# Kernel tuning notes

Hardware: AMD Instinct MI355X
Metric: run time of the kernel (lower is better)

Reference implementation:

```python
"""Hybrid streaming-encoder layer: parallel multi-scale causal pooling mixer and chunked gated linear attention (GLA), both Mamba-style SiLU-gated, merged by per-channel sigmoid gates (Griffin-style), with adaLN conditioning and RMSNorm.

Inputs:  x (BATCH, SEQ, D_MODEL) float32, c (BATCH, D_MODEL) float32, per-layer parameters stacked over DEPTH.
Output:  y (BATCH, SEQ, D_MODEL).
"""
import jax, jax.numpy as jnp
from jax import lax
import numpy as np

D_MODEL = 1024
BATCH = 8
SEQ = 4096
DEPTH = 1

CHUNK = 64
EPS = 1e-6

POOL_WIDTH = D_MODEL
POOL_WINDOWS = (2, 4, 8, 16)
POOL_GROUPS = len(POOL_WINDOWS)
POOL_GROUP_DIM = POOL_WIDTH // POOL_GROUPS

GLA_HEADS = 4
GLA_KEY_DIM = D_MODEL // 2
GLA_VAL_DIM = D_MODEL
GLA_HEAD_K = GLA_KEY_DIM // GLA_HEADS
GLA_HEAD_V = GLA_VAL_DIM // GLA_HEADS
GLA_GATE_RANK = 16
GLA_GATE_NORMALIZER = 16.0

SPLITS = (
    POOL_WIDTH,
    POOL_WIDTH,
    GLA_KEY_DIM,
    GLA_KEY_DIM,
    GLA_VAL_DIM,
    GLA_VAL_DIM,
    GLA_GATE_RANK,
    D_MODEL,
    D_MODEL,
)
IN_WIDTH = sum(SPLITS)
SPLIT_POINTS = tuple(int(v) for v in np.cumsum(SPLITS)[:-1])


def rmsnorm(x, gain):
    xf = x.astype(jnp.float32)
    y = xf * lax.rsqrt(jnp.mean(xf * xf, axis=-1, keepdims=True) + EPS)
    return (y * gain.astype(jnp.float32)).astype(x.dtype)


def causal_multiscale_pool(u):
    """u: (B,S,POOL_WIDTH) -> trailing-window mean minus token, (B,S,G,Cg)."""
    B, S, _ = u.shape
    ug = u.reshape(B, S, POOL_GROUPS, POOL_GROUP_DIM).astype(jnp.float32)
    cs = jnp.cumsum(ug, axis=1)
    t = jnp.arange(1, S + 1, dtype=jnp.float32)
    outs = []
    for gi, w in enumerate(POOL_WINDOWS):
        csg = cs[:, :, gi]
        prev = jnp.pad(csg, ((0, 0), (w, 0), (0, 0)))[:, :S]
        cnt = jnp.minimum(t, float(w))[None, :, None]
        outs.append((csg - prev) / cnt)
    mean = jnp.stack(outs, axis=2)
    return (mean - ug).astype(u.dtype)


def gla_chunked(q, k, v, log_a):
    """Causal GLA. q,k,log_a: (B,S,H,dk); v: (B,S,H,dv) -> (B,S,H,dv).
    S_t = diag(a_t) S_{t-1} + k_t^T v_t ; o_t = q_t S_t, computed chunkwise."""
    B, S, H, dk = q.shape
    dv = v.shape[-1]
    N = S // CHUNK

    def to_chunks(t):
        return t.reshape(B, N, CHUNK, H, -1).transpose(0, 3, 1, 2, 4)

    qc = to_chunks(q.astype(jnp.float32)) * (dk ** -0.5)
    kc = to_chunks(k.astype(jnp.float32))
    vc = to_chunks(v.astype(jnp.float32))
    gc = to_chunks(log_a.astype(jnp.float32))
    b = jnp.cumsum(gc, axis=3)
    b_last = b[:, :, :, -1:, :]
    q_dec = qc * jnp.exp(b)
    k_inv = kc * jnp.exp(-b)
    k_to_end = kc * jnp.exp(b_last - b)
    decay_chunk = jnp.exp(b_last[:, :, :, 0, :])

    mask = jnp.tril(jnp.ones((CHUNK, CHUNK), dtype=bool))
    scores = jnp.einsum('bhnid,bhnjd->bhnij', q_dec, k_inv)
    scores = jnp.where(mask, scores, 0.0)
    o_intra = jnp.einsum('bhnij,bhnjv->bhniv', scores, vc)

    def step(state, inp):
        q_n, k_n, v_n, dec_n = inp
        o_n = jnp.einsum('bhid,bhdv->bhiv', q_n, state)
        state = state * dec_n[..., None] + jnp.einsum('bhjd,bhjv->bhdv', k_n, v_n)
        return state, o_n

    xs = (q_dec.transpose(2, 0, 1, 3, 4), k_to_end.transpose(2, 0, 1, 3, 4),
          vc.transpose(2, 0, 1, 3, 4), decay_chunk.transpose(2, 0, 1, 3))
    s0 = jnp.zeros((B, H, dk, dv), jnp.float32)
    _, o_inter = lax.scan(step, s0, xs)
    o = o_intra + o_inter.transpose(1, 2, 0, 3, 4)
    return o.transpose(0, 2, 3, 1, 4).reshape(B, S, H, dv).astype(q.dtype)


def hybrid_layer(x, c, g_norm, w_ada, b_ada, w_in, w_pool_group, pool_scale,
                 w_alpha_up, b_alpha, g_gla_head, w_pool_out, w_gla_out, w_out):
    B, S, D = x.shape
    mod = jax.nn.silu(c) @ w_ada + b_ada
    shift, scale, gate = jnp.split(mod, 3, axis=-1)
    h = rmsnorm(x, g_norm) * (1.0 + scale[:, None]) + shift[:, None]

    z = h @ w_in
    (pv, pg, q, k, v, gg, a_low, mg_pool, mg_gla) = jnp.split(z, SPLIT_POINTS, axis=-1)

    pooled = causal_multiscale_pool(pv)
    mixed = jnp.einsum('bsgc,gcd->bsgd', pooled, w_pool_group).reshape(B, S, POOL_WIDTH)
    y_pool = mixed * pool_scale * jax.nn.silu(pg)

    log_a = jax.nn.log_sigmoid((a_low @ w_alpha_up + b_alpha).astype(jnp.float32)) / GLA_GATE_NORMALIZER
    o = gla_chunked(q.reshape(B, S, GLA_HEADS, GLA_HEAD_K),
                    k.reshape(B, S, GLA_HEADS, GLA_HEAD_K),
                    v.reshape(B, S, GLA_HEADS, GLA_HEAD_V),
                    log_a.reshape(B, S, GLA_HEADS, GLA_HEAD_K))
    o = rmsnorm(o, g_gla_head).reshape(B, S, GLA_VAL_DIM)
    y_gla = o * jax.nn.silu(gg)

    merged = (jax.nn.sigmoid(mg_pool) * (y_pool @ w_pool_out)
              + jax.nn.sigmoid(mg_gla) * (y_gla @ w_gla_out))
    out = merged @ w_out
    return x + gate[:, None] * out


def setup_inputs(seed: int = 0) -> dict:
    key = jax.random.key(seed)
    ks = jax.random.split(key, 16)
    D = D_MODEL
    f32 = jnp.float32
    nrm = lambda k, shape, s: (jax.random.normal(k, shape, f32) * s)
    return {
        "x": nrm(ks[0], (BATCH, SEQ, D), 1.0),
        "c": nrm(ks[1], (BATCH, D), 1.0),
        "g_norm": 1.0 + nrm(ks[2], (DEPTH, D), 0.02),
        "w_ada": nrm(ks[3], (DEPTH, D, 3 * D), 0.5 * D ** -0.5),
        "b_ada": nrm(ks[4], (DEPTH, 3 * D), 0.02),
        "w_in": nrm(ks[5], (DEPTH, D, IN_WIDTH), D ** -0.5),
        "w_pool_group": nrm(ks[6], (DEPTH, POOL_GROUPS, POOL_GROUP_DIM, POOL_GROUP_DIM), POOL_GROUP_DIM ** -0.5),
        "pool_scale": 1.0 + nrm(ks[7], (DEPTH, POOL_WIDTH), 0.1),
        "w_alpha_up": nrm(ks[8], (DEPTH, GLA_GATE_RANK, GLA_KEY_DIM), GLA_GATE_RANK ** -0.5),
        "b_alpha": nrm(ks[9], (DEPTH, GLA_KEY_DIM), 0.1),
        "g_gla_head": 1.0 + nrm(ks[10], (DEPTH, GLA_HEAD_V), 0.02),
        "w_pool_out": nrm(ks[11], (DEPTH, POOL_WIDTH, D), POOL_WIDTH ** -0.5),
        "w_gla_out": nrm(ks[12], (DEPTH, GLA_VAL_DIM, D), GLA_VAL_DIM ** -0.5),
        "w_out": nrm(ks[13], (DEPTH, D, D), D ** -0.5),
        "g_final": 1.0 + nrm(ks[14], (D,), 0.02),
    }


def reference(x, c, g_norm, w_ada, b_ada, w_in, w_pool_group, pool_scale,
              w_alpha_up, b_alpha, g_gla_head, w_pool_out, w_gla_out, w_out, g_final):
    h = x
    for l in range(DEPTH):
        h = hybrid_layer(h, c, g_norm[l], w_ada[l], b_ada[l], w_in[l], w_pool_group[l],
                         pool_scale[l], w_alpha_up[l], b_alpha[l], g_gla_head[l],
                         w_pool_out[l], w_gla_out[l], w_out[l])
    return rmsnorm(h, g_final)
```

## Files before the change

kernel.hip:

```cpp
#include <hip/hip_runtime.h>
#include <hip/hip_cooperative_groups.h>
#include <cstdio>
namespace cg = cooperative_groups;

#define LAS __attribute__((address_space(3)))
typedef unsigned short bf16_t;
typedef short bf16x8 __attribute__((ext_vector_type(8)));
typedef float f32x4 __attribute__((ext_vector_type(4)));
typedef unsigned u32x4 __attribute__((ext_vector_type(4)));
typedef unsigned u32x2 __attribute__((ext_vector_type(2)));

constexpr int DM = 1024, NB = 8, SEQ = 4096, MTOK = NB * SEQ;
constexpr int INW = 7184, ZLD = 7168;
constexpr int ZC_PV = 0, ZC_SPG = 1024, ZC_Q = 2048, ZC_K = 2560, ZC_V = 3072, ZC_SGG = 4096, ZC_SMP = 5120, ZC_SMG = 6144;
constexpr int ZC_YPOOL = 0, ZC_MERGED = 1024, ZC_POOLED = 2048, ZC_T = 2048, ZC_YGLA = 4096;
constexpr float EPSV = 1e-6f;
constexpr size_t WS_Z = 0;
constexpr size_t WS_WINT = WS_Z + (size_t)MTOK * ZLD * 2;
constexpr size_t WS_WPGT = WS_WINT + (size_t)ZLD * 1024 * 2;
constexpr size_t WS_WPOT = WS_WPGT + (size_t)1024 * 256 * 2;
constexpr size_t WS_WGOT = WS_WPOT + (size_t)1024 * 1024 * 2;
constexpr size_t WS_WOT = WS_WGOT + (size_t)1024 * 1024 * 2;
constexpr size_t WS_MOD = WS_WOT + (size_t)1024 * 1024 * 2;
constexpr size_t WS_ALOW = WS_MOD + (size_t)8 * 3072 * 4;
constexpr size_t WS_PG = WS_ALOW + (size_t)MTOK * 16 * 4;
constexpr size_t WS_DEC = WS_PG + (size_t)2048 * 4096 * 2;
constexpr size_t WS_BAR = WS_DEC + (size_t)2048 * 128 * 4;
constexpr size_t WS_END = WS_BAR + 4096;
constexpr size_t DO_H = 0;
constexpr size_t DO_QD = 0;
constexpr size_t DO_KET = (size_t)MTOK * 512 * 2;
constexpr size_t DO_O = (size_t)MTOK * 1024 * 2;
constexpr int LDS_BYTES = 131072;

struct Params {
    const float *x, *c, *g_norm, *w_ada, *b_ada, *w_in, *w_pg, *pool_scale, *w_up, *b_alpha, *g_gla, *w_po, *w_go, *w_out, *g_final;
    float* out; unsigned char* ws;
};

typedef __bf16 bf16x2_t __attribute__((ext_vector_type(2)));
typedef float f32x2_t __attribute__((ext_vector_type(2)));
__device__ __forceinline__ unsigned cvt_pk_bf16(float lo, float hi) { const f32x2_t f = {lo, hi}; const bf16x2_t b = __builtin_convertvector(f, bf16x2_t); return __builtin_bit_cast(unsigned, b); }
__device__ __forceinline__ float bf_lo(unsigned u) { return __uint_as_float(u << 16); }
__device__ __forceinline__ float bf_hi(unsigned u) { return __uint_as_float(u & 0xffff0000u); }
__device__ __forceinline__ float bf1(bf16_t b) { return __uint_as_float(((unsigned)b) << 16); }
__device__ __forceinline__ float wave_sum(float v) {
#pragma unroll
    for (int o = 1; o < 64; o <<= 1) v += __shfl_xor(v, o);
    return v;
}
__device__ __forceinline__ float sigmoid_f(float x) { return __builtin_amdgcn_rcpf(1.0f + __expf(-x)); }
__device__ __forceinline__ float silu_f(float x) { return x * sigmoid_f(x); }
// ... 166 lines not shown
    static constexpr bool PERM = true;
    bf16_t* Z;
    __device__ __forceinline__ void operator()(const AccT& acc, const pg8::Unit& u, int, int, int, int) const {
        const int t_ = fresh_tid(), l_ = t_ & 63, w_ = __builtin_amdgcn_readfirstlane(t_ >> 6), wr = w_ >> 2, wc = w_ & 3, fr = l_ & 15, fq = l_ >> 4;
        const int row0 = u.pm * 256 + wr * 64 + fr, col0 = u.pn * 256 + wc * 32 + 8 * fq;
#pragma unroll
        for (int ai = 0; ai < 2; ++ai)
#pragma unroll
            for (int m = 0; m < 4; ++m)
#pragma unroll
                for (int bj = 0; bj < 2; ++bj) { bf16_t* rowp = Z + (size_t)(row0 + ai * 128 + m * 16) * ZLD + col0 + bj * 128;
                    f32x4 g0, g1; unpack8(*(const u32x4*)(rowp + ZC_SMP), g0, g1);
                    *(u32x4*)(rowp + ZC_T) = pack8(acc[ai][bj][m][0] * g0, acc[ai][bj][m][1] * g1);
                    if (bj) asm volatile("" ::: "memory"); }
    }
};
struct EpiMerge {
    static constexpr bool PERM = true;
    bf16_t* Z;
    __device__ __forceinline__ void operator()(const AccT& acc, const pg8::Unit& u, int, int, int, int) const {
        const int t_ = fresh_tid(), l_ = t_ & 63, w_ = __builtin_amdgcn_readfirstlane(t_ >> 6), wr = w_ >> 2, wc = w_ & 3, fr = l_ & 15, fq = l_ >> 4;
        const int row0 = u.pm * 256 + wr * 64 + fr, col0 = u.pn * 256 + wc * 32 + 8 * fq;
#pragma unroll
        for (int ai = 0; ai < 2; ++ai)
#pragma unroll
            for (int m = 0; m < 4; ++m)
#pragma unroll
                for (int bj = 0; bj < 2; ++bj) { bf16_t* rowp = Z + (size_t)(row0 + ai * 128 + m * 16) * ZLD + col0 + bj * 128;
                    f32x4 g0, g1, t0, t1; unpack8(*(const u32x4*)(rowp + ZC_SMG), g0, g1); unpack8(*(const u32x4*)(rowp + ZC_T), t0, t1);
                    *(u32x4*)(rowp + ZC_MERGED) = pack8(t0 + acc[ai][bj][m][0] * g0, t1 + acc[ai][bj][m][1] * g1);
                    if (bj) asm volatile("" ::: "memory"); }
    }
};
struct EpiOut {
    static constexpr bool PERM = false;
    const float* x; const float* mod; float* out;
    __device__ __forceinline__ void operator()(const AccT& acc, const pg8::Unit& u, int, int, int, int) const {
        const int t_ = fresh_tid(), l_ = t_ & 63, w_ = __builtin_amdgcn_readfirstlane(t_ >> 6), wr = w_ >> 2, wc = w_ & 3, fr = l_ & 15, fq = l_ >> 4;
        const int row0 = u.pm * 256 + wr * 64 + fr, col0 = u.pn * 256 + wc * 32 + 4 * fq;
        const float* gate = mod + (size_t)(u.pm >> 4) * 3072 + 2048 + col0;
        f32x4 gv[2][2];
#pragma unroll
        for (int bj = 0; bj < 2; ++bj)
#pragma unroll
            for (int n = 0; n < 2; ++n) gv[bj][n] = *(const f32x4*)(gate + bj * 128 + n * 16);
#pragma unroll
        for (int ai = 0; ai < 2; ++ai)
#pragma unroll
            for (int m = 0; m < 4; ++m) { const size_t off = (size_t)(row0 + ai * 128 + m * 16) * DM + col0;
#pragma unroll
                for (int bj = 0; bj < 2; ++bj)
#pragma unroll
                    for (int n = 0; n < 2; ++n) { const f32x4 xv = *(const f32x4*)(x + off + bj * 128 + n * 16);
                        *(f32x4*)(out + off + bj * 128 + n * 16) = xv + gv[bj][n] * acc[ai][bj][m][n]; } }
    }
};

__device__ __forceinline__ void tr_item(const float* W, int ldw, int K, bf16_t* WT, int row_off, float* scr, int kb, int nb, int lane) {
    const int k0 = 64 * kb, n0 = 32 * nb;
#pragma unroll 8
    for (int i = 0; i < 32; ++i) { const int kk = 2 * i + (lane >> 5); scr[kk * 33 + (lane & 31)] = W[(size_t)(k0 + kk) * ldw + n0 + (lane & 31)]; }
    LDS_WAIT();
    const int c = lane & 7;
#pragma unroll
    for (int j = 0; j < 4; ++j) { const int n = (lane >> 3) + 8 * j; const float* s = scr + (8 * c) * 33 + n;
        u32x4 o; o.x = cvt_pk_bf16(s[0 * 33], s[1 * 33]); o.y = cvt_pk_bf16(s[2 * 33], s[3 * 33]); o.z = cvt_pk_bf16(s[4 * 33], s[5 * 33]); o.w = cvt_pk_bf16(s[6 * 33], s[7 * 33]);
        *(u32x4*)(WT + (size_t)(row_off + n0 + n) * K + k0 + 8 * c) = o; }
    LDS_WAIT();
}
__device__ __forceinline__ void phase0(const Params& p, unsigned char* shm) {
    const int tid = fresh_tid(), lane = tid & 63, wave = __builtin_amdgcn_readfirstlane(tid >> 6);
    float* mod = (float*)(p.ws + WS_MOD);
    if (blockIdx.x < 192) {
        float* sc = (float*)shm; float* red = (float*)(shm + 32768);
        for (int i = tid; i < 8192; i += 512) sc[i] = silu_f(p.c[i]);
        __syncthreads();
        const int col = tid & 15, ks = tid >> 4, n = blockIdx.x * 16 + col;
        float a[8];
#pragma unroll
        for (int b = 0; b < 8; ++b) a[b] = 0.f;
#pragma unroll 4
        for (int kk = 0; kk < 32; ++kk) { const int k = ks * 32 + kk; const float w = p.w_ada[(size_t)k * 3072 + n];
#pragma unroll
            for (int b = 0; b < 8; ++b) a[b] += sc[b * 1024 + k] * w; }
#pragma unroll
        for (int b = 0; b < 8; ++b) red[(ks * 8 + b) * 16 + col] = a[b];
        __syncthreads();
// ... 61 lines not shown
    bf16_t* qd_s = (bf16_t*)shm; bf16_t* ki_s = (bf16_t*)(shm + 64 * QP * 2);
    float* al_s = (float*)(shm + 2 * 64 * QP * 2); float* gsum = al_s + 1024;
    const bf16_t* Z = (const bf16_t*)(p.ws + WS_Z); const float* ALOW = (const float*)(p.ws + WS_ALOW);
    bf16_t* QD = (bf16_t*)((unsigned char*)p.out + DO_QD); bf16_t* KET = (bf16_t*)((unsigned char*)p.out + DO_KET);
    bf16_t* PG = (bf16_t*)(p.ws + WS_PG); float* DEC = (float*)(p.ws + WS_DEC);
    const int d = tid & 127, tg = tid >> 7;
    for (int ku = 0; ku < 8; ++ku) {
        const int u = (vid & 7) * 256 + (vid >> 3) + 32 * ku;
        const int bh = u >> 6, n = u & 63, b = bh >> 2, h = bh & 3; const int row0 = b * SEQ + n * 64;
        if (tid < 256) *(f32x4*)(al_s + tid * 4) = *(const f32x4*)(ALOW + (size_t)row0 * 16 + tid * 4);
        float wup[16];
#pragma unroll
        for (int r = 0; r < 16; ++r) wup[r] = p.w_up[r * 512 + h * 128 + d];
        const float ba = p.b_alpha[h * 128 + d];
        __syncthreads();
        float bl[16]; float run = 0.f;
#pragma unroll
        for (int i = 0; i < 16; ++i) { const float* al = al_s + (tg * 16 + i) * 16; float xg = ba;
#pragma unroll
            for (int r = 0; r < 16; ++r) xg += al[r] * wup[r];
            const float ls = fminf(xg, 0.f) - __logf(1.0f + __expf(-fabsf(xg)));
            run += ls * 0.0625f; bl[i] = run; }
        gsum[tg * 128 + d] = run;
        __syncthreads();
        float prefix = 0.f, total = 0.f;
#pragma unroll
        for (int g2 = 0; g2 < 4; ++g2) { const float gs = gsum[g2 * 128 + d]; total += gs; if (g2 < tg) prefix += gs; }
        float kev[16];
#pragma unroll
        for (int i = 0; i < 16; ++i) { const int t = tg * 16 + i; const float bb = bl[i] + prefix;
            const float q = bf1(Z[(size_t)(row0 + t) * ZLD + ZC_Q + h * 128 + d]), k = bf1(Z[(size_t)(row0 + t) * ZLD + ZC_K + h * 128 + d]);
            const float qdv = q * 0.08838834764831845f * __expf(bb), kiv = k * __expf(-bb); kev[i] = k * __expf(total - bb);
            const unsigned pk = cvt_pk_bf16(qdv, kiv);
            qd_s[t * QP + d] = (bf16_t)(pk & 0xffffu); ki_s[t * QP + d] = (bf16_t)(pk >> 16);
            QD[(size_t)(row0 + t) * 512 + h * 128 + d] = (bf16_t)(pk & 0xffffu); }
        { u32x4 w0, w1;
          w0.x = cvt_pk_bf16(kev[0], kev[1]); w0.y = cvt_pk_bf16(kev[2], kev[3]); w0.z = cvt_pk_bf16(kev[4], kev[5]); w0.w = cvt_pk_bf16(kev[6], kev[7]);
          w1.x = cvt_pk_bf16(kev[8], kev[9]); w1.y = cvt_pk_bf16(kev[10], kev[11]); w1.z = cvt_pk_bf16(kev[12], kev[13]); w1.w = cvt_pk_bf16(kev[14], kev[15]);
          bf16_t* kp = KET + ((size_t)u * 128 + d) * 64 + tg * 16; *(u32x4*)kp = w0; *(u32x4*)(kp + 8) = w1; }
        if (tg == 0) DEC[u * 128 + d] = __expf(total);
        __syncthreads();
        const int it = wave >> 1, fr = lane & 15, fq = lane >> 4;
#pragma unroll
        for (int j2 = 0; j2 < 2; ++j2) { const int jt = (wave & 1) * 2 + j2; f32x4 acc = (f32x4){0.f, 0.f, 0.f, 0.f};
            if (jt <= it) {
#pragma unroll
                for (int kk = 0; kk < 4; ++kk) { const bf16x8 aq = *(const bf16x8*)(qd_s + (it * 16 + fr) * QP + kk * 32 + fq * 8), bk = *(const bf16x8*)(ki_s + (jt * 16 + fr) * QP + kk * 32 + fq * 8);
                    acc = __builtin_amdgcn_mfma_f32_16x16x32_bf16(bk, aq, acc, 0, 0, 0); } }
            const int i = it * 16 + fr, j0 = jt * 16 + fq * 4;
#pragma unroll
            for (int e = 0; e < 4; ++e) if (j0 + e > i) acc[e] = 0.f;
            u32x2 w; w.x = cvt_pk_bf16(acc[0], acc[1]); w.y = cvt_pk_bf16(acc[2], acc[3]);
            *(u32x2*)(PG + (size_t)u * 4096 + i * 64 + j0) = w; }
        __syncthreads();
    }
}

constexpr int VP = 72, SP = 136;
__device__ __forceinline__ void phase4(const Params& p, unsigned char* shm, int vid) {
    const int tid = fresh_tid(), lane = tid & 63, wave = __builtin_amdgcn_readfirstlane(tid >> 6);
    bf16_t* vT = (bf16_t*)shm;
    bf16_t* ST = (bf16_t*)(shm + 2 * 32 * VP * 2);
    bf16_t* Z = (bf16_t*)(p.ws + WS_Z);
    const bf16_t* QD = (const bf16_t*)((unsigned char*)p.out + DO_QD); const bf16_t* KET = (const bf16_t*)((unsigned char*)p.out + DO_KET);
    const bf16_t* PG = (const bf16_t*)(p.ws + WS_PG); const float* DEC = (const float*)(p.ws + WS_DEC);
    bf16_t* O = (bf16_t*)((unsigned char*)p.out + DO_O);
    const int fr = lane & 15, fq = lane >> 4, it = wave >> 1, ct = wave & 1, dt = wave;
    {
        const int b = vid & 7, h = vid >> 6, s = (vid >> 3) & 7, bh = b * 4 + h;
        for (int i = tid; i < 32 * SP; i += 512) ST[i] = 0;
        f32x4 sacc[2]; sacc[0] = (f32x4){0.f, 0.f, 0.f, 0.f}; sacc[1] = sacc[0];
        const int vj = tid >> 3, vc = (tid & 7) * 4;
        for (int n = 0; n < 64; ++n) {
            const int u = bh * 64 + n, row0 = b * SEQ + n * 64, buf = n & 1;
            bf16x8 Pf[2], Qf[4], Kf[2];
#pragma unroll
            for (int kk = 0; kk < 2; ++kk) Pf[kk] = *(const bf16x8*)(PG + (size_t)u * 4096 + (it * 16 + fr) * 64 + kk * 32 + fq * 8);
#pragma unroll
            for (int kk = 0; kk < 4; ++kk) Qf[kk] = *(const bf16x8*)(QD + (size_t)(row0 + it * 16 + fr) * 512 + h * 128 + kk * 32 + fq * 8);
#pragma unroll
            for (int kk = 0; kk < 2; ++kk) Kf[kk] = *(const bf16x8*)(KET + ((size_t)u * 128 + dt * 16 + fr) * 64 + kk * 32 + fq * 8);
            const f32x4 decv = *(const f32x4*)(DEC + u * 128 + dt * 16 + fq * 4);
            const u32x2 vv = *(const u32x2*)(Z + (size_t)(row0 + vj) * ZLD + ZC_V + h * 256 + s * 32 + vc);
            bf16_t* vb = vT + buf * 32 * VP;
            vb[(vc + 0) * VP + vj] = (bf16_t)(vv.x & 0xffffu); vb[(vc + 1) * VP + vj] = (bf16_t)(vv.x >> 16);
            vb[(vc + 2) * VP + vj] = (bf16_t)(vv.y & 0xffffu); vb[(vc + 3) * VP + vj] = (bf16_t)(vv.y >> 16);
            __syncthreads();
            bf16x8 Vf[2][2], Vo[2], Sf[4];
#pragma unroll
            for (int c2 = 0; c2 < 2; ++c2)
#pragma unroll
                for (int kk = 0; kk < 2; ++kk) Vf[c2][kk] = *(const bf16x8*)(vb + (c2 * 16 + fr) * VP + kk * 32 + fq * 8);
#pragma unroll
            for (int kk = 0; kk < 2; ++kk) Vo[kk] = *(const bf16x8*)(vb + (ct * 16 + fr) * VP + kk * 32 + fq * 8);
            const bf16_t* sb = ST + buf * 32 * SP;
#pragma unroll
            for (int kk = 0; kk < 4; ++kk) Sf[kk] = *(const bf16x8*)(sb + (ct * 16 + fr) * SP + kk * 32 + fq * 8);
            f32x4 oacc = (f32x4){0.f, 0.f, 0.f, 0.f};
#pragma unroll
            for (int kk = 0; kk < 2; ++kk) oacc = __builtin_amdgcn_mfma_f32_16x16x32_bf16(Vo[kk], Pf[kk], oacc, 0, 0, 0);
#pragma unroll
            for (int kk = 0; kk < 4; ++kk) oacc = __builtin_amdgcn_mfma_f32_16x16x32_bf16(Sf[kk], Qf[kk], oacc, 0, 0, 0);
            { u32x2 w; w.x = cvt_pk_bf16(oacc[0], oacc[1]); w.y = cvt_pk_bf16(oacc[2], oacc[3]);
              *(u32x2*)(O + (size_t)(row0 + it * 16 + fr) * 1024 + h * 256 + s * 32 + ct * 16 + fq * 4) = w; }
            bf16_t* sn = ST + (buf ^ 1) * 32 * SP;
#pragma unroll
            for (int c2 = 0; c2 < 2; ++c2) { sacc[c2] = sacc[c2] * decv;
#pragma unroll
                for (int kk = 0; kk < 2; ++kk) sacc[c2] = __builtin_amdgcn_mfma_f32_16x16x32_bf16(Kf[kk], Vf[c2][kk], sacc[c2], 0, 0, 0);
                u32x2 w; w.x = cvt_pk_bf16(sacc[c2][0], sacc[c2][1]); w.y = cvt_pk_bf16(sacc[c2][2], sacc[c2][3]);
                *(u32x2*)(sn + (c2 * 16 + fr) * SP + dt * 16 + fq * 4) = w; }
        }
        __syncthreads();
    }
    {
        const int item = (vid >> 3) * 512 + tid;
        const int cv = item & 127, b = vid & 7, t0 = (item >> 7) * 32, c = cv * 8, w = 2 << (cv >> 5);
        const bf16_t* src = Z + (size_t)b * SEQ * ZLD + ZC_PV + c; bf16_t* dst = Z + (size_t)b * SEQ * ZLD + ZC_POOLED + c;
        f32x4 s0 = (f32x4){0.f, 0.f, 0.f, 0.f}, s1 = s0;
        for (int j = 1; j <= w; ++j) { const int t = t0 - j; if (t >= 0) { f32x4 a0, a1; unpack8(*(const u32x4*)(src + (size_t)t * ZLD), a0, a1); s0 += a0; s1 += a1; } }
        for (int t = t0; t < t0 + 32; ++t) {
            f32x4 c0, c1; unpack8(*(const u32x4*)(src + (size_t)t * ZLD), c0, c1); s0 += c0; s1 += c1;
            if (t - w >= 0) { f32x4 a0, a1; unpack8(*(const u32x4*)(src + (size_t)(t - w) * ZLD), a0, a1); s0 -= a0; s1 -= a1; }
            const float inv = 1.0f / (float)((t + 1 < w) ? (t + 1) : w);
            *(u32x4*)(dst + (size_t)t * ZLD) = pack8(s0 * inv - c0, s1 * inv - c1);
        }
    }
}

__device__ __forceinline__ void phase5a(const Params& p, int vid) {
    const int tid = fresh_tid(), lane = tid & 63, wave = __builtin_amdgcn_readfirstlane(tid >> 6);
    bf16_t* Z = (bf16_t*)(p.ws + WS_Z); const bf16_t* O = (const bf16_t*)((unsigned char*)p.out + DO_O);
    for (int kr = 0; kr < 16; ++kr) {
        const int row = (vid & 7) * SEQ + (vid >> 3) * 8 + wave + 256 * kr;
#pragma unroll
        for (int j = 0; j < 2; ++j) { const int c = 8 * lane + 512 * j;
            f32x4 o0, o1; unpack8(*(const u32x4*)(O + (size_t)row * 1024 + c), o0, o1);
            float ss = (o0[0] * o0[0] + o0[1] * o0[1]) + (o0[2] * o0[2] + o0[3] * o0[3]) + (o1[0] * o1[0] + o1[1] * o1[1]) + (o1[2] * o1[2] + o1[3] * o1[3]);
#pragma unroll
            for (int of = 1; of < 32; of <<= 1) ss += __shfl_xor(ss, of);
            const float rstd = 1.0f / sqrtf(ss * (1.f / 256.f) + EPSV);
            const f32x4 g0 = *(const f32x4*)(p.g_gla + (c & 255)), g1 = *(const f32x4*)(p.g_gla + (c & 255) + 4);
            bf16_t* zp = Z + (size_t)row * ZLD + ZC_SGG + c;
            f32x4 s0, s1; unpack8(*(const u32x4*)zp, s0, s1);
            *(u32x4*)zp = pack8(o0 * rstd * g0 * s0, o1 * rstd * g1 * s1); }
    }
}
__device__ __forceinline__ void phase8(const Params& p, int vid) {
    const int tid = fresh_tid(), lane = tid & 63, wave = __builtin_amdgcn_readfirstlane(tid >> 6);
    for (int kr = 0; kr < 16; ++kr) {
        const int row = (vid & 7) * SEQ + (vid >> 3) * 8 + wave + 256 * kr;
        f32x4* yr = (f32x4*)(p.out + (size_t)row * DM) + lane;
        f32x4 v[4]; float s = 0.f;
#pragma unroll
        for (int j = 0; j < 4; ++j) { v[j] = yr[64 * j]; s += (v[j][0] * v[j][0] + v[j][1] * v[j][1]) + (v[j][2] * v[j][2] + v[j][3] * v[j][3]); }
        const float rstd = 1.0f / sqrtf(wave_sum(s) * (1.f / DM) + EPSV);
#pragma unroll
        for (int j = 0; j < 4; ++j) yr[64 * j] = v[j] * rstd * *(const f32x4*)(p.g_final + 4 * lane + 256 * j);
    }
}

#define GRID_SEAM() do { __builtin_amdgcn_fence(__ATOMIC_RELEASE, "agent"); asm volatile("s_waitcnt vmcnt(0) lgkmcnt(0)" ::: "memory"); __syncthreads(); \
    bar_epoch += 1u; \
    if (threadIdx.x == 0) { __hip_atomic_fetch_add(bar_ctr, 1u, __ATOMIC_RELEASE, __HIP_MEMORY_SCOPE_AGENT); \
        const unsigned target_ = bar_epoch * gridDim.x; \
        while (__hip_atomic_load(bar_ctr, __ATOMIC_RELAXED, __HIP_MEMORY_SCOPE_AGENT) < target_) __builtin_amdgcn_s_sleep(2); \
        __builtin_amdgcn_fence(__ATOMIC_ACQUIRE, "agent"); } \
    __syncthreads(); __builtin_amdgcn_fence(__ATOMIC_ACQUIRE, "agent"); asm volatile("s_waitcnt vmcnt(0)" ::: "memory"); } while (0)
#define XCD_SEAM() do { asm volatile("s_waitcnt vmcnt(0) lgkmcnt(0)" ::: "memory"); __syncthreads(); \
    x_epoch += 1u; \
    if (threadIdx.x == 0) { __hip_atomic_fetch_add(x_ctr, 1u, __ATOMIC_RELAXED, __HIP_MEMORY_SCOPE_AGENT); \
        const unsigned target_ = x_epoch * 32u; \
        while (__hip_atomic_load(x_ctr, __ATOMIC_RELAXED, __HIP_MEMORY_SCOPE_AGENT) < target_) __builtin_amdgcn_s_sleep(1); \
        __builtin_amdgcn_fence(__ATOMIC_ACQUIRE, "agent"); asm volatile("s_waitcnt vmcnt(0)" ::: "memory"); } \
    __syncthreads(); } while (0)
#define SEAM() do { if (affine) XCD_SEAM(); else GRID_SEAM(); } while (0)
__global__ void __launch_bounds__(512, 2) hybrid_fwd(Params p) {
    extern __shared__ __attribute__((aligned(16))) unsigned char shm[];
    cg::grid_group grid = cg::this_grid();
    const int tid0 = threadIdx.x;
    LAS unsigned char* lds = (LAS unsigned char*)shm;
    bf16_t* Z = (bf16_t*)(p.ws + WS_Z);
    const int G = gridDim.x;
    unsigned* bar_ctr = (unsigned*)(p.ws + WS_BAR); unsigned bar_epoch = 0u;
    unsigned* census = bar_ctr + 16;
    if (tid0 == 0) { const unsigned xcc = (unsigned)__builtin_amdgcn_s_getreg((3 << 11) | 20) & 0xFu;
        const unsigned ord = __hip_atomic_fetch_add(census + (xcc & 7u), 1u, __ATOMIC_RELAXED, __HIP_MEMORY_SCOPE_AGENT);
        ((unsigned*)shm)[0] = xcc & 7u; ((unsigned*)shm)[1] = ord; }
    __syncthreads();
    const unsigned my_xcc = (unsigned)__builtin_amdgcn_readfirstlane((int)((unsigned*)shm)[0]), my_ord = (unsigned)__builtin_amdgcn_readfirstlane((int)((unsigned*)shm)[1]);
    __syncthreads();
    grid.sync();

    phase0(p, shm);
    GRID_SEAM();
    bool affine; int vid;
    {
        unsigned cnt[8];
#pragma unroll
        for (int x = 0; x < 8; ++x) cnt[x] = __hip_atomic_load(census + x, __ATOMIC_RELAXED, __HIP_MEMORY_SCOPE_AGENT);
        if (my_ord < 32u) vid = (int)(my_ord * 8u + my_xcc);
        else { unsigned k = my_ord - 32u;
#pragma unroll
            for (int x = 0; x < 8; ++x) if ((unsigned)x < my_xcc && cnt[x] > 32u) k += cnt[x] - 32u;
            vid = -1;
#pragma unroll
            for (int x = 0; x < 8; ++x) { const unsigned holes = cnt[x] < 32u ? 32u - cnt[x] : 0u;
                if (vid < 0) { if (k < holes) vid = (int)((cnt[x] + k) * 8u + (unsigned)x); else k -= holes; } }
            if (vid < 0) vid = (int)blockIdx.x; }
        vid = __builtin_amdgcn_readfirstlane(vid);
        bool a = (G == 256);
#pragma unroll
        for (int x = 0; x < 8; ++x) a = a && (cnt[x] == 32u);
        affine = a;
    }
    unsigned* x_ctr = bar_ctr + 64 * (1 + (vid & 7)); unsigned x_epoch = 0u;
    const int cid = vid;
    phase1(p, shm, vid);
    SEAM();
    {
        pg8::Gemm g{(const bf16_t*)((unsigned char*)p.out + DO_H), (const bf16_t*)(p.ws + WS_WINT), 1024, 1024, 1024, 0};
        pg8::StaticOrder S; S.init(MTOK, ZLD, G, cid); EpiZ E{Z};
        pg8::gemm_phase<EpiZ>(lds, g, S, E);
#ifdef DBL_G1
        pg8::gemm_phase<EpiZ>(lds, g, S, E);
#endif
    }
    SEAM();
    phase3(p, shm, vid);
#ifdef DBL_P3
    __syncthreads(); phase3(p, shm, vid);
#endif
    SEAM();
    phase4(p, shm, vid);
#ifdef DBL_P4
    __syncthreads(); phase4(p, shm, vid);
#endif
    SEAM();
    phase5a(p, vid);
    {
        pg8::Gemm g{Z + ZC_POOLED, (const bf16_t*)(p.ws + WS_WPGT), ZLD, 256, 256, 512};
        pg8::StaticOrder S; S.init(MTOK, 1024, G, cid); EpiPool E{Z, p.pool_scale};
        pg8::gemm_phase<EpiPool>(lds, g, S, E);
    }
    SEAM();
    {
        pg8::Gemm g3{Z + ZC_YPOOL, (const bf16_t*)(p.ws + WS_WPOT), ZLD, 1024, 1024, 0};
        pg8::StaticOrder S; S.init(MTOK, 1024, G, cid); EpiT E3{Z};
        pg8::gemm_phase<EpiT>(lds, g3, S, E3);
        pg8::Gemm g4{Z + ZC_YGLA, (const bf16_t*)(p.ws + WS_WGOT), ZLD, 1024, 1024, 0};
        EpiMerge E4{Z};
        pg8::gemm_phase<EpiMerge>(lds, g4, S, E4);
    }
    SEAM();
    {
        pg8::Gemm g{Z + ZC_MERGED, (const bf16_t*)(p.ws + WS_WOT), ZLD, 1024, 1024, 0};
        pg8::StaticOrder S; S.init(MTOK, 1024, G, cid); EpiOut E{p.x, (const float*)(p.ws + WS_MOD), p.out};
        pg8::gemm_phase<EpiOut>(lds, g, S, E);
    }
    SEAM();
    phase8(p, vid);
}

extern "C" void kernel_launch(void* const* d_in, const int* in_sizes, int n_in, void* d_out, int out_size, void* d_ws, size_t ws_size, hipStream_t stream) {
    static int grid_blocks = 0;
    if (grid_blocks == 0) {
        if (ws_size < WS_END) { fprintf(stderr, "kernel_launch: workspace too small (%zu < %zu)\n", ws_size, (size_t)WS_END); grid_blocks = -1; return; }
        int dev = 0, cus = 0, per_cu = 0;
        hipGetDevice(&dev);
        hipDeviceGetAttribute(&cus, hipDeviceAttributeMultiprocessorCount, dev);
        if (hipFuncSetAttribute((const void*)hybrid_fwd, hipFuncAttributeMaxDynamicSharedMemorySize, LDS_BYTES) != hipSuccess) { fprintf(stderr, "kernel_launch: hipFuncSetAttribute failed\n"); grid_blocks = -1; return; }
        hipOccupancyMaxActiveBlocksPerMultiprocessor(&per_cu, (const void*)hybrid_fwd, 512, LDS_BYTES);
        if (per_cu < 1) per_cu = 1;
        grid_blocks = cus * per_cu;
        if (grid_blocks != 256) { fprintf(stderr, "kernel_launch: built for a 256-workgroup resident grid, got %d\n", grid_blocks); if (grid_blocks > 256) grid_blocks = 256; }
        (void)hipGetLastError();
    }
    if (grid_blocks < 0) return;
    Params p{};
    p.x = (const float*)d_in[0]; p.c = (const float*)d_in[1]; p.g_norm = (const float*)d_in[2]; p.w_ada = (const float*)d_in[3]; p.b_ada = (const float*)d_in[4];
    p.w_in = (const float*)d_in[5]; p.w_pg = (const float*)d_in[6]; p.pool_scale = (const float*)d_in[7]; p.w_up = (const float*)d_in[8]; p.b_alpha = (const float*)d_in[9];
    p.g_gla = (const float*)d_in[10]; p.w_po = (const float*)d_in[11]; p.w_go = (const float*)d_in[12]; p.w_out = (const float*)d_in[13]; p.g_final = (const float*)d_in[14];
    p.out = (float*)d_out; p.ws = (unsigned char*)d_ws;
    (void)hipMemsetAsync((unsigned char*)d_ws + WS_BAR, 0, 4096, stream);
    void* args[] = {&p};
    hipError_t e = hipLaunchCooperativeKernel((const void*)hybrid_fwd, dim3(grid_blocks), dim3(512), args, LDS_BYTES, stream);
    if (e != hipSuccess) fprintf(stderr, "cooperative launch failed: %s (grid %d)\n", hipGetErrorString(e), grid_blocks);
}
```

Before: 1.426 ms.

## Fuse residual gating into final norm, fragment-tile GLA buffers, software-pipeline scan loads

The final GEMM epilogue now writes bf16 results into the Z scratch instead of fp32 residual output. The final RMSNorm phase performs the x + gate*u residual and normalizes two rows per iteration, removing one fp32 read-modify-write pass over the output. The PG, QD and KET intermediates are stored in MFMA fragment order so the scan phase reads them with contiguous vector loads. The chunk scan loop is unrolled by four with loads issued three steps ahead to hide global latency, at the cost of more registers. The pooling loop also batches its loads eight rows at a time.

```diff
diff --git a/kernel.hip b/kernel.hip
--- a/kernel.hip
+++ b/kernel.hip
@@ -11,13 +11,13 @@
 typedef unsigned u32x2 __attribute__((ext_vector_type(2)));
 
 constexpr int DM = 1024, NB = 8, SEQ = 4096, MTOK = NB * SEQ;
-constexpr int INW = 7184, ZLD = 7168;
+constexpr int INW = 7184, ZN = 7168, ZLD = 7168;
 constexpr int ZC_PV = 0, ZC_SPG = 1024, ZC_Q = 2048, ZC_K = 2560, ZC_V = 3072, ZC_SGG = 4096, ZC_SMP = 5120, ZC_SMG = 6144;
 constexpr int ZC_YPOOL = 0, ZC_MERGED = 1024, ZC_POOLED = 2048, ZC_T = 2048, ZC_YGLA = 4096;
 constexpr float EPSV = 1e-6f;
 constexpr size_t WS_Z = 0;
 constexpr size_t WS_WINT = WS_Z + (size_t)MTOK * ZLD * 2;
-constexpr size_t WS_WPGT = WS_WINT + (size_t)ZLD * 1024 * 2;
+constexpr size_t WS_WPGT = WS_WINT + (size_t)ZN * 1024 * 2;
 constexpr size_t WS_WPOT = WS_WPGT + (size_t)1024 * 256 * 2;
 constexpr size_t WS_WGOT = WS_WPOT + (size_t)1024 * 1024 * 2;
 constexpr size_t WS_WOT = WS_WGOT + (size_t)1024 * 1024 * 2;
@@ -250,27 +250,19 @@
                     if (bj) asm volatile("" ::: "memory"); }
     }
 };
-struct EpiOut {
-    static constexpr bool PERM = false;
-    const float* x; const float* mod; float* out;
+struct EpiU {
+    static constexpr bool PERM = true;
+    bf16_t* Z;
     __device__ __forceinline__ void operator()(const AccT& acc, const pg8::Unit& u, int, int, int, int) const {
         const int t_ = fresh_tid(), l_ = t_ & 63, w_ = __builtin_amdgcn_readfirstlane(t_ >> 6), wr = w_ >> 2, wc = w_ & 3, fr = l_ & 15, fq = l_ >> 4;
-        const int row0 = u.pm * 256 + wr * 64 + fr, col0 = u.pn * 256 + wc * 32 + 4 * fq;
-        const float* gate = mod + (size_t)(u.pm >> 4) * 3072 + 2048 + col0;
-        f32x4 gv[2][2];
-#pragma unroll
-        for (int bj = 0; bj < 2; ++bj)
-#pragma unroll
-            for (int n = 0; n < 2; ++n) gv[bj][n] = *(const f32x4*)(gate + bj * 128 + n * 16);
+        const int row0 = u.pm * 256 + wr * 64 + fr, col0 = u.pn * 256 + wc * 32 + 8 * fq;
 #pragma unroll
         for (int ai = 0; ai < 2; ++ai)
 #pragma unroll
-            for (int m = 0; m < 4; ++m) { const size_t off = (size_t)(row0 + ai * 128 + m * 16) * DM + col0;
+            for (int m = 0; m < 4; ++m)
 #pragma unroll
                 for (int bj = 0; bj < 2; ++bj)
-#pragma unroll
-                    for (int n = 0; n < 2; ++n) { const f32x4 xv = *(const f32x4*)(x + off + bj * 128 + n * 16);
-                        *(f32x4*)(out + off + bj * 128 + n * 16) = xv + gv[bj][n] * acc[ai][bj][m][n]; } }
+                    *(u32x4*)(Z + (size_t)(row0 + ai * 128 + m * 16) * ZLD + col0 + bj * 128 + ZC_T) = pack8(acc[ai][bj][m][0], acc[ai][bj][m][1]);
     }
 };
 
@@ -398,31 +390,79 @@
             const float q = bf1(Z[(size_t)(row0 + t) * ZLD + ZC_Q + h * 128 + d]), k = bf1(Z[(size_t)(row0 + t) * ZLD + ZC_K + h * 128 + d]);
             const float qdv = q * 0.08838834764831845f * __expf(bb), kiv = k * __expf(-bb); kev[i] = k * __expf(total - bb);
             const unsigned pk = cvt_pk_bf16(qdv, kiv);
-            qd_s[t * QP + d] = (bf16_t)(pk & 0xffffu); ki_s[t * QP + d] = (bf16_t)(pk >> 16);
-            QD[(size_t)(row0 + t) * 512 + h * 128 + d] = (bf16_t)(pk & 0xffffu); }
+            qd_s[t * QP + d] = (bf16_t)(pk & 0xffffu); ki_s[t * QP + d] = (bf16_t)(pk >> 16); }
         { u32x4 w0, w1;
           w0.x = cvt_pk_bf16(kev[0], kev[1]); w0.y = cvt_pk_bf16(kev[2], kev[3]); w0.z = cvt_pk_bf16(kev[4], kev[5]); w0.w = cvt_pk_bf16(kev[6], kev[7]);
           w1.x = cvt_pk_bf16(kev[8], kev[9]); w1.y = cvt_pk_bf16(kev[10], kev[11]); w1.z = cvt_pk_bf16(kev[12], kev[13]); w1.w = cvt_pk_bf16(kev[14], kev[15]);
-          bf16_t* kp = KET + ((size_t)u * 128 + d) * 64 + tg * 16; *(u32x4*)kp = w0; *(u32x4*)(kp + 8) = w1; }
+          bf16_t* kp = KET + ((((size_t)u * 8 + (d >> 4)) * 2 + (tg >> 1)) * 64 + (tg & 1) * 32 + (d & 15)) * 8; *(u32x4*)kp = w0; *(u32x4*)(kp + 128) = w1; }
         if (tg == 0) DEC[u * 128 + d] = __expf(total);
         __syncthreads();
         const int it = wave >> 1, fr = lane & 15, fq = lane >> 4;
+        bf16x8 aq[4];
+#pragma unroll
+        for (int kk = 0; kk < 4; ++kk) aq[kk] = *(const bf16x8*)(qd_s + (it * 16 + fr) * QP + kk * 32 + fq * 8);
+        if ((wave & 1) == 0) {
+#pragma unroll
+            for (int kk = 0; kk < 4; ++kk) *(bf16x8*)(QD + ((((size_t)u * 4 + it) * 4 + kk) * 64 + lane) * 8) = aq[kk]; }
 #pragma unroll
         for (int j2 = 0; j2 < 2; ++j2) { const int jt = (wave & 1) * 2 + j2; f32x4 acc = (f32x4){0.f, 0.f, 0.f, 0.f};
             if (jt <= it) {
 #pragma unroll
-                for (int kk = 0; kk < 4; ++kk) { const bf16x8 aq = *(const bf16x8*)(qd_s + (it * 16 + fr) * QP + kk * 32 + fq * 8), bk = *(const bf16x8*)(ki_s + (jt * 16 + fr) * QP + kk * 32 + fq * 8);
-                    acc = __builtin_amdgcn_mfma_f32_16x16x32_bf16(bk, aq, acc, 0, 0, 0); } }
+                for (int kk = 0; kk < 4; ++kk) { const bf16x8 bk = *(const bf16x8*)(ki_s + (jt * 16 + fr) * QP + kk * 32 + fq * 8);
+                    acc = __builtin_amdgcn_mfma_f32_16x16x32_bf16(bk, aq[kk], acc, 0, 0, 0); } }
             const int i = it * 16 + fr, j0 = jt * 16 + fq * 4;
 #pragma unroll
             for (int e = 0; e < 4; ++e) if (j0 + e > i) acc[e] = 0.f;
             u32x2 w; w.x = cvt_pk_bf16(acc[0], acc[1]); w.y = cvt_pk_bf16(acc[2], acc[3]);
-            *(u32x2*)(PG + (size_t)u * 4096 + i * 64 + j0) = w; }
+            *(u32x2*)(PG + ((((size_t)u * 4 + it) * 2 + (jt >> 1)) * 64 + ((jt & 1) * 2 + (fq >> 1)) * 16 + fr) * 8 + (fq & 1) * 4) = w; }
         __syncthreads();
     }
 }
 
 constexpr int VP = 72, SP = 136;
+struct ScanRegs { bf16x8 Pf[2], Qf[4], Kf[2]; f32x4 decv; u32x2 vv; };
+__device__ __forceinline__ void scan_load(ScanRegs& r, const bf16_t* PG, const bf16_t* QD, const bf16_t* KET, const float* DEC, const bf16_t* Z,
+                                          int u, int row0, int h, int s, int it, int dt, int fr, int fq, int vj, int vc) {
+#pragma unroll
+    for (int kk = 0; kk < 2; ++kk) r.Pf[kk] = *(const bf16x8*)(PG + ((((size_t)u * 4 + it) * 2 + kk) * 64 + fq * 16 + fr) * 8);
+#pragma unroll
+    for (int kk = 0; kk < 4; ++kk) r.Qf[kk] = *(const bf16x8*)(QD + ((((size_t)u * 4 + it) * 4 + kk) * 64 + fq * 16 + fr) * 8);
+#pragma unroll
+    for (int kk = 0; kk < 2; ++kk) r.Kf[kk] = *(const bf16x8*)(KET + ((((size_t)u * 8 + dt) * 2 + kk) * 64 + fq * 16 + fr) * 8);
+    r.decv = *(const f32x4*)(DEC + u * 128 + dt * 16 + fq * 4);
+    r.vv = *(const u32x2*)(Z + (size_t)(row0 + vj) * ZLD + ZC_V + h * 256 + s * 32 + vc);
+}
+__device__ __forceinline__ void scan_step(const ScanRegs& r, f32x4 (&sacc)[2], bf16_t* vT, bf16_t* ST, bf16_t* O, int buf, int row0, int h, int s,
+                                          int it, int ct, int dt, int fr, int fq, int vj, int vc) {
+    bf16_t* vb = vT + buf * 32 * VP;
+    vb[(vc + 0) * VP + vj] = (bf16_t)(r.vv.x & 0xffffu); vb[(vc + 1) * VP + vj] = (bf16_t)(r.vv.x >> 16);
+    vb[(vc + 2) * VP + vj] = (bf16_t)(r.vv.y & 0xffffu); vb[(vc + 3) * VP + vj] = (bf16_t)(r.vv.y >> 16);
+    __syncthreads();
+    bf16x8 Vf[2][2], Vo[2], Sf[4];
+#pragma unroll
+    for (int c2 = 0; c2 < 2; ++c2)
+#pragma unroll
+        for (int kk = 0; kk < 2; ++kk) Vf[c2][kk] = *(const bf16x8*)(vb + (c2 * 16 + fr) * VP + kk * 32 + fq * 8);
+#pragma unroll
+    for (int kk = 0; kk < 2; ++kk) Vo[kk] = *(const bf16x8*)(vb + (ct * 16 + fr) * VP + kk * 32 + fq * 8);
+    const bf16_t* sb = ST + buf * 32 * SP;
+#pragma unroll
+    for (int kk = 0; kk < 4; ++kk) Sf[kk] = *(const bf16x8*)(sb + (ct * 16 + fr) * SP + kk * 32 + fq * 8);
+    f32x4 oacc = (f32x4){0.f, 0.f, 0.f, 0.f};
+#pragma unroll
+    for (int kk = 0; kk < 2; ++kk) oacc = __builtin_amdgcn_mfma_f32_16x16x32_bf16(Vo[kk], r.Pf[kk], oacc, 0, 0, 0);
+#pragma unroll
+    for (int kk = 0; kk < 4; ++kk) oacc = __builtin_amdgcn_mfma_f32_16x16x32_bf16(Sf[kk], r.Qf[kk], oacc, 0, 0, 0);
+    { u32x2 w; w.x = cvt_pk_bf16(oacc[0], oacc[1]); w.y = cvt_pk_bf16(oacc[2], oacc[3]);
+      *(u32x2*)(O + (size_t)(row0 + it * 16 + fr) * 1024 + h * 256 + s * 32 + ct * 16 + fq * 4) = w; }
+    bf16_t* sn = ST + (buf ^ 1) * 32 * SP;
+#pragma unroll
+    for (int c2 = 0; c2 < 2; ++c2) { sacc[c2] = sacc[c2] * r.decv;
+#pragma unroll
+        for (int kk = 0; kk < 2; ++kk) sacc[c2] = __builtin_amdgcn_mfma_f32_16x16x32_bf16(r.Kf[kk], Vf[c2][kk], sacc[c2], 0, 0, 0);
+        u32x2 w; w.x = cvt_pk_bf16(sacc[c2][0], sacc[c2][1]); w.y = cvt_pk_bf16(sacc[c2][2], sacc[c2][3]);
+        *(u32x2*)(sn + (c2 * 16 + fr) * SP + dt * 16 + fq * 4) = w; }
+}
 __device__ __forceinline__ void phase4(const Params& p, unsigned char* shm, int vid) {
     const int tid = fresh_tid(), lane = tid & 63, wave = __builtin_amdgcn_readfirstlane(tid >> 6);
     bf16_t* vT = (bf16_t*)shm;
@@ -437,46 +477,19 @@
         for (int i = tid; i < 32 * SP; i += 512) ST[i] = 0;
         f32x4 sacc[2]; sacc[0] = (f32x4){0.f, 0.f, 0.f, 0.f}; sacc[1] = sacc[0];
         const int vj = tid >> 3, vc = (tid & 7) * 4;
-        for (int n = 0; n < 64; ++n) {
-            const int u = bh * 64 + n, row0 = b * SEQ + n * 64, buf = n & 1;
-            bf16x8 Pf[2], Qf[4], Kf[2];
-#pragma unroll
-            for (int kk = 0; kk < 2; ++kk) Pf[kk] = *(const bf16x8*)(PG + (size_t)u * 4096 + (it * 16 + fr) * 64 + kk * 32 + fq * 8);
-#pragma unroll
-            for (int kk = 0; kk < 4; ++kk) Qf[kk] = *(const bf16x8*)(QD + (size_t)(row0 + it * 16 + fr) * 512 + h * 128 + kk * 32 + fq * 8);
-#pragma unroll
-            for (int kk = 0; kk < 2; ++kk) Kf[kk] = *(const bf16x8*)(KET + ((size_t)u * 128 + dt * 16 + fr) * 64 + kk * 32 + fq * 8);
-            const f32x4 decv = *(const f32x4*)(DEC + u * 128 + dt * 16 + fq * 4);
-            const u32x2 vv = *(const u32x2*)(Z + (size_t)(row0 + vj) * ZLD + ZC_V + h * 256 + s * 32 + vc);
-            bf16_t* vb = vT + buf * 32 * VP;
-            vb[(vc + 0) * VP + vj] = (bf16_t)(vv.x & 0xffffu); vb[(vc + 1) * VP + vj] = (bf16_t)(vv.x >> 16);
-            vb[(vc + 2) * VP + vj] = (bf16_t)(vv.y & 0xffffu); vb[(vc + 3) * VP + vj] = (bf16_t)(vv.y >> 16);
-            __syncthreads();
-            bf16x8 Vf[2][2], Vo[2], Sf[4];
-#pragma unroll
-            for (int c2 = 0; c2 < 2; ++c2)
-#pragma unroll
-                for (int kk = 0; kk < 2; ++kk) Vf[c2][kk] = *(const bf16x8*)(vb + (c2 * 16 + fr) * VP + kk * 32 + fq * 8);
-#pragma unroll
-            for (int kk = 0; kk < 2; ++kk) Vo[kk] = *(const bf16x8*)(vb + (ct * 16 + fr) * VP + kk * 32 + fq * 8);
-            const bf16_t* sb = ST + buf * 32 * SP;
-#pragma unroll
-            for (int kk = 0; kk < 4; ++kk) Sf[kk] = *(const bf16x8*)(sb + (ct * 16 + fr) * SP + kk * 32 + fq * 8);
-            f32x4 oacc = (f32x4){0.f, 0.f, 0.f, 0.f};
-#pragma unroll
-            for (int kk = 0; kk < 2; ++kk) oacc = __builtin_amdgcn_mfma_f32_16x16x32_bf16(Vo[kk], Pf[kk], oacc, 0, 0, 0);
-#pragma unroll
-            for (int kk = 0; kk < 4; ++kk) oacc = __builtin_amdgcn_mfma_f32_16x16x32_bf16(Sf[kk], Qf[kk], oacc, 0, 0, 0);
-            { u32x2 w; w.x = cvt_pk_bf16(oacc[0], oacc[1]); w.y = cvt_pk_bf16(oacc[2], oacc[3]);
-              *(u32x2*)(O + (size_t)(row0 + it * 16 + fr) * 1024 + h * 256 + s * 32 + ct * 16 + fq * 4) = w; }
-            bf16_t* sn = ST + (buf ^ 1) * 32 * SP;
-#pragma unroll
-            for (int c2 = 0; c2 < 2; ++c2) { sacc[c2] = sacc[c2] * decv;
-#pragma unroll
-                for (int kk = 0; kk < 2; ++kk) sacc[c2] = __builtin_amdgcn_mfma_f32_16x16x32_bf16(Kf[kk], Vf[c2][kk], sacc[c2], 0, 0, 0);
-                u32x2 w; w.x = cvt_pk_bf16(sacc[c2][0], sacc[c2][1]); w.y = cvt_pk_bf16(sacc[c2][2], sacc[c2][3]);
-                *(u32x2*)(sn + (c2 * 16 + fr) * SP + dt * 16 + fq * 4) = w; }
+        const int u0 = bh * 64, r0 = b * SEQ;
+        ScanRegs r0s, r1s, r2s, r3s;
+#define SCAN_LD(R, N) do { const int n_ = (N) < 64 ? (N) : 63; scan_load(R, PG, QD, KET, DEC, Z, u0 + n_, r0 + n_ * 64, h, s, it, dt, fr, fq, vj, vc); } while (0)
+#define SCAN_ST(R, N) scan_step(R, sacc, vT, ST, O, (N) & 1, r0 + (N) * 64, h, s, it, ct, dt, fr, fq, vj, vc)
+        SCAN_LD(r0s, 0); SCAN_LD(r1s, 1); SCAN_LD(r2s, 2);
+        for (int n = 0; n < 64; n += 4) {
+            SCAN_LD(r3s, n + 3); SCAN_ST(r0s, n);
+            SCAN_LD(r0s, n + 4); SCAN_ST(r1s, n + 1);
+            SCAN_LD(r1s, n + 5); SCAN_ST(r2s, n + 2);
+            SCAN_LD(r2s, n + 6); SCAN_ST(r3s, n + 3);
         }
+#undef SCAN_LD
+#undef SCAN_ST
         __syncthreads();
     }
     {
@@ -485,11 +498,17 @@
         const bf16_t* src = Z + (size_t)b * SEQ * ZLD + ZC_PV + c; bf16_t* dst = Z + (size_t)b * SEQ * ZLD + ZC_POOLED + c;
         f32x4 s0 = (f32x4){0.f, 0.f, 0.f, 0.f}, s1 = s0;
         for (int j = 1; j <= w; ++j) { const int t = t0 - j; if (t >= 0) { f32x4 a0, a1; unpack8(*(const u32x4*)(src + (size_t)t * ZLD), a0, a1); s0 += a0; s1 += a1; } }
-        for (int t = t0; t < t0 + 32; ++t) {
-            f32x4 c0, c1; unpack8(*(const u32x4*)(src + (size_t)t * ZLD), c0, c1); s0 += c0; s1 += c1;
-            if (t - w >= 0) { f32x4 a0, a1; unpack8(*(const u32x4*)(src + (size_t)(t - w) * ZLD), a0, a1); s0 -= a0; s1 -= a1; }
-            const float inv = 1.0f / (float)((t + 1 < w) ? (t + 1) : w);
-            *(u32x4*)(dst + (size_t)t * ZLD) = pack8(s0 * inv - c0, s1 * inv - c1);
+        for (int tb = t0; tb < t0 + 32; tb += 8) {
+            u32x4 cur[8], old[8];
+#pragma unroll
+            for (int e = 0; e < 8; ++e) { cur[e] = *(const u32x4*)(src + (size_t)(tb + e) * ZLD);
+                const int to = tb + e - w; old[e] = *(const u32x4*)(src + (size_t)(to >= 0 ? to : 0) * ZLD); }
+#pragma unroll
+            for (int e = 0; e < 8; ++e) { const int t = tb + e;
+                f32x4 c0, c1; unpack8(cur[e], c0, c1); s0 += c0; s1 += c1;
+                if (t - w >= 0) { f32x4 a0, a1; unpack8(old[e], a0, a1); s0 -= a0; s1 -= a1; }
+                const float inv = 1.0f / (float)((t + 1 < w) ? (t + 1) : w);
+                *(u32x4*)(dst + (size_t)t * ZLD) = pack8(s0 * inv - c0, s1 * inv - c1); }
         }
     }
 }
@@ -514,15 +533,27 @@
 }
 __device__ __forceinline__ void phase8(const Params& p, int vid) {
     const int tid = fresh_tid(), lane = tid & 63, wave = __builtin_amdgcn_readfirstlane(tid >> 6);
-    for (int kr = 0; kr < 16; ++kr) {
-        const int row = (vid & 7) * SEQ + (vid >> 3) * 8 + wave + 256 * kr;
-        f32x4* yr = (f32x4*)(p.out + (size_t)row * DM) + lane;
-        f32x4 v[4]; float s = 0.f;
-#pragma unroll
-        for (int j = 0; j < 4; ++j) { v[j] = yr[64 * j]; s += (v[j][0] * v[j][0] + v[j][1] * v[j][1]) + (v[j][2] * v[j][2] + v[j][3] * v[j][3]); }
-        const float rstd = 1.0f / sqrtf(wave_sum(s) * (1.f / DM) + EPSV);
-#pragma unroll
-        for (int j = 0; j < 4; ++j) yr[64 * j] = v[j] * rstd * *(const f32x4*)(p.g_final + 4 * lane + 256 * j);
+    const bf16_t* Z = (const bf16_t*)(p.ws + WS_Z); const float* gate = (const float*)(p.ws + WS_MOD) + (size_t)(vid & 7) * 3072 + 2048;
+    f32x4 gt[4], gf[4];
+#pragma unroll
+    for (int j = 0; j < 4; ++j) { gt[j] = *(const f32x4*)(gate + 4 * lane + 256 * j); gf[j] = *(const f32x4*)(p.g_final + 4 * lane + 256 * j); }
+    for (int kr = 0; kr < 16; kr += 2) {
+        const int rowa = (vid & 7) * SEQ + (vid >> 3) * 8 + wave + 256 * kr, rowb = rowa + 256;
+        f32x4 xa[4], xb[4]; u32x2 ua[4], ub[4];
+#pragma unroll
+        for (int j = 0; j < 4; ++j) { xa[j] = *(const f32x4*)(p.x + (size_t)rowa * DM + 4 * lane + 256 * j); xb[j] = *(const f32x4*)(p.x + (size_t)rowb * DM + 4 * lane + 256 * j);
+            ua[j] = *(const u32x2*)(Z + (size_t)rowa * ZLD + ZC_T + 4 * lane + 256 * j); ub[j] = *(const u32x2*)(Z + (size_t)rowb * ZLD + ZC_T + 4 * lane + 256 * j); }
+        float sa = 0.f, sb = 0.f;
+#pragma unroll
+        for (int j = 0; j < 4; ++j) {
+            xa[j] += gt[j] * (f32x4){bf_lo(ua[j].x), bf_hi(ua[j].x), bf_lo(ua[j].y), bf_hi(ua[j].y)};
+            xb[j] += gt[j] * (f32x4){bf_lo(ub[j].x), bf_hi(ub[j].x), bf_lo(ub[j].y), bf_hi(ub[j].y)};
+            sa += (xa[j][0] * xa[j][0] + xa[j][1] * xa[j][1]) + (xa[j][2] * xa[j][2] + xa[j][3] * xa[j][3]);
+            sb += (xb[j][0] * xb[j][0] + xb[j][1] * xb[j][1]) + (xb[j][2] * xb[j][2] + xb[j][3] * xb[j][3]); }
+        const float ra = 1.0f / sqrtf(wave_sum(sa) * (1.f / DM) + EPSV), rb = 1.0f / sqrtf(wave_sum(sb) * (1.f / DM) + EPSV);
+#pragma unroll
+        for (int j = 0; j < 4; ++j) { *(f32x4*)(p.out + (size_t)rowa * DM + 4 * lane + 256 * j) = xa[j] * ra * gf[j];
+                                      *(f32x4*)(p.out + (size_t)rowb * DM + 4 * lane + 256 * j) = xb[j] * rb * gf[j]; }
     }
 }
 
@@ -586,7 +617,7 @@
     SEAM();
     {
         pg8::Gemm g{(const bf16_t*)((unsigned char*)p.out + DO_H), (const bf16_t*)(p.ws + WS_WINT), 1024, 1024, 1024, 0};
-        pg8::StaticOrder S; S.init(MTOK, ZLD, G, cid); EpiZ E{Z};
+        pg8::StaticOrder S; S.init(MTOK, ZN, G, cid); EpiZ E{Z};
         pg8::gemm_phase<EpiZ>(lds, g, S, E);
 #ifdef DBL_G1
         pg8::gemm_phase<EpiZ>(lds, g, S, E);
@@ -617,12 +648,16 @@
         pg8::Gemm g4{Z + ZC_YGLA, (const bf16_t*)(p.ws + WS_WGOT), ZLD, 1024, 1024, 0};
         EpiMerge E4{Z};
         pg8::gemm_phase<EpiMerge>(lds, g4, S, E4);
+#ifdef DBL_P6
+        pg8::gemm_phase<EpiT>(lds, g3, S, E3);
+        pg8::gemm_phase<EpiMerge>(lds, g4, S, E4);
+#endif
     }
     SEAM();
     {
         pg8::Gemm g{Z + ZC_MERGED, (const bf16_t*)(p.ws + WS_WOT), ZLD, 1024, 1024, 0};
-        pg8::StaticOrder S; S.init(MTOK, 1024, G, cid); EpiOut E{p.x, (const float*)(p.ws + WS_MOD), p.out};
-        pg8::gemm_phase<EpiOut>(lds, g, S, E);
+        pg8::StaticOrder S; S.init(MTOK, 1024, G, cid); EpiU E{Z};
+        pg8::gemm_phase<EpiU>(lds, g, S, E);
     }
     SEAM();
     phase8(p, vid);
```

New measurement: 1.265 ms. -11.3%, faster.
